# Kernel tuning notes

Measured on AMD Instinct MI355X. Metric: run time of the kernel, lower is better.

Reference implementation:

```python
import math
import jax
import jax.numpy as jnp
from jax import lax

D_MODEL = 1024
BATCH = 4
SEQ = 8192
DEPTH = 2

GRID_W = 64
CTX_LEN = 256
N_EVEN = (DEPTH + 1) // 2
N_ODD = DEPTH // 2
N_MOD = 9
D_FF = 2816
EPS = 1e-6
HEAD_DIM = 64
ROPE_BASE = 10000.0
BLOCK = 128

S5_WIDTH = 512
S5_GROUP = 16
S5_GROUPS = S5_WIDTH // S5_GROUP
S5_STATE = 64
SWA_HEADS = 8
SWA_KV_HEADS = 2
SWA_WINDOW = 128
EVEN_IN = S5_WIDTH + (SWA_HEADS + 2 * SWA_KV_HEADS) * HEAD_DIM
EVEN_MIX = S5_WIDTH + SWA_HEADS * HEAD_DIM

LRU_WIDTH = 512
LRU_BLOCKS = 8
LRU_BLOCK_DIM = LRU_WIDTH // LRU_BLOCKS
CONV_W = 4
LRU_C = 8.0
DIFF_HEADS = 4
DIFF_HALF = HEAD_DIM
DIFF_V = 2 * DIFF_HALF
ODD_IN = 2 * LRU_WIDTH + 3 * DIFF_HEADS * DIFF_V
ODD_MIX = LRU_WIDTH + DIFF_HEADS * DIFF_V


F32 = jnp.float32


def rms_norm(x, g):
    xf = x.astype(F32)
    y = xf * lax.rsqrt(jnp.mean(xf * xf, axis=-1, keepdims=True) + EPS)
    return (y * g.astype(F32)).astype(x.dtype)


def modulate(h, shift, scale):
    return h * (1.0 + scale) + shift


def swiglu(h, w13, w2):
    g, u = jnp.split(h @ w13, 2, axis=-1)
    return (jax.nn.silu(g) * u) @ w2


def axial_rope_tables(n_tokens, dim):
    rows = n_tokens // GRID_W
    row = jnp.repeat(jnp.arange(rows), GRID_W).astype(F32)
    col = jnp.tile(jnp.arange(GRID_W), rows).astype(F32)
    quarter = dim // 4
    inv = ROPE_BASE ** (-jnp.arange(quarter, dtype=F32) / quarter)
    ang = jnp.concatenate([row[:, None] * inv, col[:, None] * inv], axis=-1)
    return jnp.cos(ang), jnp.sin(ang)


def apply_rope(x, cos, sin):
    x1, x2 = jnp.split(x, 2, axis=-1)
    c = cos[None, :, None, :]
    s = sin[None, :, None, :]
    return jnp.concatenate([x1 * c - x2 * s, x1 * s + x2 * c], axis=-1).astype(x.dtype)


def dwconv_centered(x, w, b):
    t = x.shape[1]
    left = CONV_W // 2
    xp = jnp.pad(x, ((0, 0), (left, CONV_W - 1 - left), (0, 0)))
    out = xp[:, 0:t] * w[0]
    for k in range(1, CONV_W):
        out = out + xp[:, k:k + t] * w[k]
    return out + b


def _lin_combine(e1, e2):
    a1, b1 = e1
    a2, b2 = e2
    return a2 * a1, a2 * b1 + b2


def _cplx_combine(e1, e2):
    a1r, a1i, b1r, b1i = e1
    a2r, a2i, b2r, b2i = e2
    return (a2r * a1r - a2i * a1i, a2r * a1i + a2i * a1r,
            a2r * b1r - a2i * b1i + b2r, a2r * b1i + a2i * b1r + b2i)


def linear_scan(a, b, h0, reverse):
    if h0 is not None:
        idx = -1 if reverse else 0
        b = b.at[:, idx].add(a[:, idx] * h0)
    _, h = lax.associative_scan(_lin_combine, (a, b), reverse=reverse, axis=1)
    return h


def _s5_direction(ul, uc, lam_re, lam_im, log_dt, b_re, b_im, c_re, c_im, reverse, need_ctx):
    lam_re = lam_re.astype(F32)
    lam_im = lam_im.astype(F32)
    dt = jnp.exp(log_dt.astype(F32))[:, None]
    mag = jnp.exp(lam_re * dt)
    ar = mag * jnp.cos(lam_im * dt)
    ai = mag * jnp.sin(lam_im * dt)
    den = lam_re * lam_re + lam_im * lam_im
    fr = ((ar - 1.0) * lam_re + ai * lam_im) / den
    fi = (ai * lam_re - (ar - 1.0) * lam_im) / den
    b_re = b_re.astype(F32)
    b_im = b_im.astype(F32)
    bbr = fr[..., None] * b_re - fi[..., None] * b_im
    bbi = fr[..., None] * b_im + fi[..., None] * b_re
    c_re = c_re.astype(F32)
    c_im = c_im.astype(F32)

    def scan(u, h0):
        t = u.shape[1]
        br = jnp.einsum('btgh,gph->btgp', u, bbr)
        bi = jnp.einsum('btgh,gph->btgp', u, bbi)
        a_r = jnp.broadcast_to(ar, (1, t) + ar.shape)
        a_i = jnp.broadcast_to(ai, (1, t) + ai.shape)
        if h0 is not None:
            idx = -1 if reverse else 0
            h0r, h0i = h0
            br = br.at[:, idx].add(ar * h0r - ai * h0i)
            bi = bi.at[:, idx].add(ar * h0i + ai * h0r)
        _, _, hr, hi = lax.associative_scan(_cplx_combine, (a_r, a_i, br, bi), reverse=reverse, axis=1)
        return hr, hi

    def readout(hr, hi):
        return jnp.einsum('btgp,ghp->btgh', hr, c_re) - jnp.einsum('btgp,ghp->btgh', hi, c_im)

    hcr, hci = scan(uc, None)
    end = 0 if reverse else -1
    hlr, hli = scan(ul, (hcr[:, end], hci[:, end]))
    y_ctx = readout(hcr, hci) if need_ctx else None
    return readout(hlr, hli), y_ctx


def s5_mixer(u_lat, u_ctx, lam_re, lam_im, log_dt, b_re, b_im, c_re, c_im, d_skip, glu_w, glu_b, need_ctx):
    bsz, t, w = u_lat.shape
    ul = u_lat.astype(F32).reshape(bsz, t, S5_GROUPS, S5_GROUP)
    uc = u_ctx.astype(F32).reshape(bsz, u_ctx.shape[1], S5_GROUPS, S5_GROUP)
    d = d_skip.astype(F32).reshape(S5_GROUPS, S5_GROUP)
    yl_f, yc_f = _s5_direction(ul, uc, lam_re[0], lam_im[0], log_dt[0], b_re[0], b_im[0], c_re[0], c_im[0], False, need_ctx)
    yl_b, yc_b = _s5_direction(ul, uc, lam_re[1], lam_im[1], log_dt[1], b_re[1], b_im[1], c_re[1], c_im[1], True, need_ctx)

    def glu(y):
        g = jax.nn.gelu(y.reshape(y.shape[0], y.shape[1], w))
        return g * jax.nn.sigmoid(g @ glu_w.astype(F32) + glu_b.astype(F32))

    y_lat = glu(yl_f + yl_b + d * ul).astype(u_lat.dtype)
    y_ctx = glu(yc_f + yc_b + d * uc).astype(u_ctx.dtype) if need_ctx else None
    return y_lat, y_ctx


def swa_attention(q, k, v, kc, vc, sink):
    bsz, s, h, dh = q.shape
    kv = k.shape[2]
    g = h // kv
    l = kc.shape[1]
    nb = s // BLOCK
    scale = dh ** -0.5
    qb = q.reshape(bsz, nb, BLOCK, kv, g, dh)

    def band(t):
        tp = jnp.pad(t, ((0, 0), (BLOCK, BLOCK), (0, 0), (0, 0))).reshape(bsz, nb + 2, BLOCK, kv, dh)
        return jnp.concatenate([tp[:, :-2], tp[:, 1:-1], tp[:, 2:]], axis=2)

    kb, vb = band(k), band(v)
    s_loc = jnp.einsum('bnqkgd,bnjkd->bnkgqj', qb, kb).astype(F32) * scale
    qpos = jnp.arange(BLOCK)[:, None] + BLOCK
    kpos = jnp.arange(3 * BLOCK)[None, :]
    kabs = jnp.arange(nb)[:, None, None] * BLOCK + kpos[None] - BLOCK
    valid = (jnp.abs(qpos - kpos) <= SWA_WINDOW)[None] & (kabs >= 0) & (kabs < s)
    s_loc = jnp.where(valid[None, :, None, None], s_loc, -jnp.inf)
    s_ctx = jnp.einsum('bnqkgd,bckd->bnkgqc', qb, kc).astype(F32) * scale
    s_sink = jnp.broadcast_to(sink.astype(F32).reshape(1, 1, kv, g, 1, 1), (bsz, nb, kv, g, BLOCK, 1))
    p = jax.nn.softmax(jnp.concatenate([s_loc, s_ctx, s_sink], axis=-1), axis=-1)
    p_loc = p[..., :3 * BLOCK].astype(v.dtype)
    p_ctx = p[..., 3 * BLOCK:3 * BLOCK + l].astype(v.dtype)
    o = jnp.einsum('bnkgqj,bnjkd->bnqkgd', p_loc, vb) + jnp.einsum('bnkgqc,bckd->bnqkgd', p_ctx, vc)
    return o.reshape(bsz, s, h * dh)


def ctx_sink_attention(qc, kc, vc, sink):
    bsz, l, h, dh = qc.shape
    kv = kc.shape[2]
    g = h // kv
    qg = qc.reshape(bsz, l, kv, g, dh)
    sc = jnp.einsum('bqkgd,bckd->bkgqc', qg, kc).astype(F32) * dh ** -0.5
    sk = jnp.broadcast_to(sink.astype(F32).reshape(1, kv, g, 1, 1), (bsz, kv, g, l, 1))
    p = jax.nn.softmax(jnp.concatenate([sc, sk], axis=-1), axis=-1)[..., :l]
    o = jnp.einsum('bkgqc,bckd->bqkgd', p.astype(vc.dtype), vc)
    return o.reshape(bsz, l, h * dh)


def even_mixer(h, hc, w_in, w_out, lam_re, lam_im, log_dt, b_re, b_im, c_re, c_im, d_skip, glu_w, glu_b,
               qk_g, sink, cos, sin, need_ctx):
    cuts = [S5_WIDTH, S5_WIDTH + SWA_HEADS * HEAD_DIM, S5_WIDTH + (SWA_HEADS + SWA_KV_HEADS) * HEAD_DIM]

    def split(z):
        bsz, t = z.shape[:2]
        u, q, k, v = jnp.split(z, cuts, axis=-1)
        q = rms_norm(q.reshape(bsz, t, SWA_HEADS, HEAD_DIM), qk_g[0])
        k = rms_norm(k.reshape(bsz, t, SWA_KV_HEADS, HEAD_DIM), qk_g[1])
        v = v.reshape(bsz, t, SWA_KV_HEADS, HEAD_DIM)
        return u, q, k, v

    u, q, k, v = split(h @ w_in)
    uc, qc, kc, vc = split(hc @ w_in)
    q = apply_rope(q, cos, sin)
    k = apply_rope(k, cos, sin)
    ya, ya_c = s5_mixer(u, uc, lam_re, lam_im, log_dt, b_re, b_im, c_re, c_im, d_skip, glu_w, glu_b, need_ctx)
    yb = swa_attention(q, k, v, kc, vc, sink)
    out = jnp.concatenate([ya, yb], axis=-1) @ w_out
    if need_ctx:
        yb_c = ctx_sink_attention(qc, kc, vc, sink)
        out_c = jnp.concatenate([ya_c, yb_c], axis=-1) @ w_out
    else:
        out_c = None
    return out, out_c


def rglru_coeffs(xc, wa, ba, wx, bx, lam):
    bsz, t, w = xc.shape
    xb = xc.reshape(bsz, t, LRU_BLOCKS, LRU_BLOCK_DIM)
    r = jax.nn.sigmoid(jnp.einsum('btnd,nde->btne', xb, wa.astype(F32)).reshape(bsz, t, w) + ba.astype(F32))
    gi = jax.nn.sigmoid(jnp.einsum('btnd,nde->btne', xb, wx.astype(F32)).reshape(bsz, t, w) + bx.astype(F32))
    log_a = -LRU_C * r * jax.nn.softplus(-lam.astype(F32))
    a = jnp.exp(log_a)
# ... rest of the reference not shown
```

## Files before the change

### kernel.hip

```cpp
#include <hip/hip_runtime.h>
#include <hip/hip_cooperative_groups.h>
#include <cstdio>
#include <cstdint>
namespace cg = cooperative_groups;

#define DI __device__ __forceinline__
typedef unsigned short bf16_t;
typedef short bf16x8 __attribute__((ext_vector_type(8)));
typedef short s16x4 __attribute__((ext_vector_type(4)));
typedef float f32x2 __attribute__((ext_vector_type(2)));
typedef float f32x4 __attribute__((ext_vector_type(4)));
typedef float f32x16 __attribute__((ext_vector_type(16)));
typedef unsigned u32x2 __attribute__((ext_vector_type(2)));
typedef unsigned u32x4 __attribute__((ext_vector_type(4)));
typedef __bf16 bf16x2_t __attribute__((ext_vector_type(2)));

constexpr int DM = 1024, NB = 4, SEQ = 8192, CTXL = 256, TL = NB * SEQ, TC = NB * CTXL, TT = TL + TC, DFF = 2816, KEYS = SEQ + CTXL;
constexpr int NMOD = 9, MODW = NMOD * DM;
constexpr int EVEN_IN = 1280, ODD_IN = 2560;
constexpr float EPSN = 1e-6f;
constexpr float LOG2E = 1.4426950408889634f;

constexpr size_t SZ_W13 = (size_t)2 * DFF * DM * 2, SZ_W2 = (size_t)DM * DFF * 2, SZ_FFN = SZ_W13 + SZ_W2;
constexpr size_t OFF_W = 0;
// ... 374 lines not shown
                const float vr = fr * br - fi * bi, vi = fr * bi + fi * br;
                const bf16_t rh = f2bf(vr), ih = f2bf(vi);
                SB_[((size_t)(dg * 4 + 0) * 64 + pp) * 16 + hh] = rh; SB_[((size_t)(dg * 4 + 1) * 64 + pp) * 16 + hh] = f2bf(vr - bf2f(rh));
                SB_[((size_t)(dg * 4 + 2) * 64 + pp) * 16 + hh] = ih; SB_[((size_t)(dg * 4 + 3) * 64 + pp) * 16 + hh] = f2bf(vi - bf2f(ih));
            }
        }
        for (int idx = blockIdx.x * 512 + tid; idx < 2 * 32 * 16 * 128; idx += gridDim.x * 512) {
            const int k = idx & 127, hh = (idx >> 7) & 15, dg = idx >> 11;
            const float v = (k & 1) ? -p.s5_c_im[((size_t)dg * 16 + hh) * 64 + (k >> 1)] : p.s5_c_re[((size_t)dg * 16 + hh) * 64 + (k >> 1)];
            const bf16_t vh = f2bf(v);
            SC_[((size_t)(dg * 2 + 0) * 16 + hh) * 128 + k] = vh; SC_[((size_t)(dg * 2 + 1) * 16 + hh) * 128 + k] = f2bf(v - bf2f(vh));
        }
    }
}

DI void normmod_phase(const int TID, const float* __restrict__ xl, float* __restrict__ xc, const float* __restrict__ g, const float* __restrict__ modl, int i_shift, int i_scale,
                      bf16_t* __restrict__ XN, int nrows, const float* __restrict__ part, int nslice) {
    const int lane = TID & 63, wave = TID >> 6;
    for (int row = blockIdx.x * 8 + wave; row < nrows; row += gridDim.x * 8) {
        const float* xr = row < TL ? xl + (size_t)row * DM : xc + (size_t)(row - TL) * DM;
        const int v = row < TL ? row / SEQ : 4;
        const float* sh = modl + (size_t)v * MODW + i_shift * DM; const float* sc = modl + (size_t)v * MODW + i_scale * DM;
        f32x4 x[4]; float ss = 0.f;
#pragma unroll
        for (int j = 0; j < 4; ++j) x[j] = *(const f32x4*)(xr + 256 * j + 4 * lane);
        if (row >= TL && nslice > 0) {
            for (int sl = 0; sl < nslice; ++sl)
#pragma unroll
                for (int j = 0; j < 4; ++j) x[j] += *(const f32x4*)(part + ((size_t)sl * TC + (row - TL)) * DM + 256 * j + 4 * lane);
#pragma unroll
            for (int j = 0; j < 4; ++j) *(f32x4*)(xc + (size_t)(row - TL) * DM + 256 * j + 4 * lane) = x[j];
        }
#pragma unroll
        for (int j = 0; j < 4; ++j) ss += x[j][0] * x[j][0] + x[j][1] * x[j][1] + x[j][2] * x[j][2] + x[j][3] * x[j][3];
        const float rstd = rsqrtf(wave_sum(ss) * (1.f / DM) + EPSN);
#pragma unroll
        for (int j = 0; j < 4; ++j) {
            const int col = 256 * j + 4 * lane;
            const f32x4 gg = *(const f32x4*)(g + col), s1 = *(const f32x4*)(sc + col), s0 = *(const f32x4*)(sh + col);
            const f32x4 y = (x[j] * rstd * gg) * (s1 + 1.0f) + s0;
            u32x2 w; w.x = pk2(y[0], y[1]); w.y = pk2(y[2], y[3]);
            *(u32x2*)(XN + (size_t)row * DM + col) = w;
        }
    }
}

DI void qkv_post_phase(const int TID, const Params& p, const bf16_t* __restrict__ Z, int ldz, int qcol, int nq, int kcol, int nk, int vcol, int nvh, int dv,
                       const float* __restrict__ gq, const float* __restrict__ gk) {
    extern __shared__ __attribute__((aligned(16))) unsigned char shb[];
    const int tid = TID, lane = tid & 63, wave = tid >> 6;
    bf16_t* Qh = (bf16_t*)(p.ws + OFF_Q); bf16_t* Kh = (bf16_t*)(p.ws + OFF_K); bf16_t* Vt = (bf16_t*)(p.ws + OFF_V);
    const f32x2* ROPE = (const f32x2*)(p.ws + OFF_ROPE);
    {
        const int hsub = lane >> 4, j = lane & 15, ngrp = (nq + nk + 3) >> 2;
        const f32x4 gq4 = *(const f32x4*)(gq + 4 * j) * (0.125f * LOG2E), gk4 = *(const f32x4*)(gk + 4 * j);
        for (int item = blockIdx.x * 8 + wave; item < TT * ngrp; item += gridDim.x * 8) {
            const int row = item / ngrp, hh = (item % ngrp) * 4 + hsub;
            const bool lat = row < TL, valid = hh < nq + nk, isq = hh < nq;
            const int b = lat ? row / SEQ : (row - TL) / CTXL;
            const int key = lat ? row % SEQ : SEQ + (row - TL) % CTXL;
            const int hd = isq ? hh : hh - nq;
            f32x4 x = {0.f, 0.f, 0.f, 0.f};
            if (valid) { const u32x2 w = *(const u32x2*)(Z + (size_t)row * ldz + (isq ? qcol : kcol) + hd * 64 + 4 * j); x = (f32x4){bflo(w.x), bfhi(w.x), bflo(w.y), bfhi(w.y)}; }
            float ss = x[0] * x[0] + x[1] * x[1] + x[2] * x[2] + x[3] * x[3];
            ss += __shfl_xor(ss, 1); ss += __shfl_xor(ss, 2); ss += __shfl_xor(ss, 4); ss += __shfl_xor(ss, 8);
            const float rstd = rsqrtf(ss * (1.f / 64.f) + EPSN);
            f32x4 y = x * rstd * (isq ? gq4 : gk4);
            f32x4 o; o[0] = __shfl_xor(y[0], 8); o[1] = __shfl_xor(y[1], 8); o[2] = __shfl_xor(y[2], 8); o[3] = __shfl_xor(y[3], 8);
            if (lat) {
                const f32x2* cs = ROPE + key * 32 + 4 * (j & 7);
#pragma unroll
                for (int e = 0; e < 4; ++e) { const f32x2 c = cs[e]; y[e] = j < 8 ? y[e] * c[0] - o[e] * c[1] : o[e] * c[1] + y[e] * c[0]; }
            }
            if (valid) {
                bf16_t* dst = (isq ? Qh + ((size_t)(b * nq + hd) * KEYS + key) * 64 : Kh + ((size_t)(b * nk + hd) * KEYS + key) * 64);
                u32x2 w; w.x = pk2(y[0], y[1]); w.y = pk2(y[2], y[3]);
                *(u32x2*)(dst + 4 * j) = w;
            }
        }
    }
    const int vc = nvh * dv, pitch = vc * 2 + 16;
    for (int item = blockIdx.x; item < TT / 64; item += gridDim.x) {
        const int row0 = item * 64;
        const bool lat = row0 < TL;
        const int b = lat ? row0 / SEQ : (row0 - TL) / CTXL;
        const int key0 = lat ? row0 % SEQ : SEQ + (row0 - TL) % CTXL;
        __syncthreads();
        for (int c = tid; c < 64 * (vc / 8); c += 512) {
            const int r = c / (vc / 8), cc = c % (vc / 8);
            *(u32x4*)(shb + r * pitch + cc * 16) = *(const u32x4*)(Z + (size_t)(row0 + r) * ldz + vcol + cc * 8);
        }
        __syncthreads();
        for (int idx = tid; idx < vc * 8; idx += 512) {
            const int tch = idx & 7, col = idx >> 3;
            unsigned short e[8];
#pragma unroll
            for (int k = 0; k < 8; ++k) e[k] = *(const unsigned short*)(shb + (8 * tch + k) * pitch + col * 2);
            u32x4 o; o.x = e[0] | ((unsigned)e[1] << 16); o.y = e[2] | ((unsigned)e[3] << 16); o.z = e[4] | ((unsigned)e[5] << 16); o.w = e[6] | ((unsigned)e[7] << 16);
            const int hd = col / dv, d = col % dv;
            *(u32x4*)(Vt + ((size_t)(b * nvh + hd) * dv + d) * KEYS + key0 + 8 * tch) = o;
        }
    }
}

#define MFMA32(a, b, c) __builtin_amdgcn_mfma_f32_32x32x16_bf16((a), (b), (c), 0, 0, 0)
constexpr int KP = 144, VP = 136;
constexpr int KT_BYTES = 64 * KP;

template <int NDT>
DI void attn_tile(const unsigned char* Kt, const unsigned char* Vtile, const bf16x8 (&qf)[4], f32x16 (&o)[NDT], float& l, float c1, float c2, int r, int h,
                  bool domask, int qk0  ) {
#pragma unroll
    for (int sub = 0; sub < 2; ++sub) {
        f32x16 st;
#pragma unroll
        for (int i = 0; i < 16; ++i) st[i] = -c2;
#pragma unroll
        for (int s = 0; s < 4; ++s) {
            const bf16x8 kf = *(const bf16x8*)(Kt + (32 * sub + r) * KP + (16 * s + 8 * h) * 2);
            st = MFMA32(kf, qf[s], st);
        }
        float pv[16];
#pragma unroll
        for (int i = 0; i < 16; ++i) {
            float e = __builtin_amdgcn_exp2f(st[i]);
            if (domask) { const int dd = qk0 - (32 * sub + (i & 3) + 8 * (i >> 2) + 4 * h); if (dd > 128 || dd < -128) e = 0.f; }
            pv[i] = e; l += e;
        }
        u32x4 w0, w1;
        w0.x = pk2(pv[0], pv[1]); w0.y = pk2(pv[2], pv[3]); w0.z = pk2(pv[4], pv[5]); w0.w = pk2(pv[6], pv[7]);
        w1.x = pk2(pv[8], pv[9]); w1.y = pk2(pv[10], pv[11]); w1.z = pk2(pv[12], pv[13]); w1.w = pk2(pv[14], pv[15]);
        const bf16x8 pf0 = __builtin_bit_cast(bf16x8, w0), pf1 = __builtin_bit_cast(bf16x8, w1);
#pragma unroll
        for (int dt = 0; dt < NDT; ++dt) {
#pragma unroll
            for (int s2 = 0; s2 < 2; ++s2) {
                const unsigned char* vp = Vtile + (32 * dt + r) * VP + (32 * sub + 16 * s2 + 4 * h) * 2;
                const s16x4 lo = *(const s16x4*)vp, hi = *(const s16x4*)(vp + 16);
                const bf16x8 vf = __builtin_shufflevector(lo, hi, 0, 1, 2, 3, 4, 5, 6, 7);
                o[dt] = MFMA32(vf, s2 ? pf1 : pf0, o[dt]);
            }
        }
    }
}

DI void diff_attn_phase(const int TID, const Params& p, bf16_t* __restrict__ MIX, float lam_init) {
    extern __shared__ __attribute__((aligned(16))) unsigned char smb[];
    const int tid = TID, lane = tid & 63, wave = tid >> 6, r = lane & 31, h = lane >> 5, rg = wave & 3, m = wave >> 2;
    const bf16_t* Qh = (const bf16_t*)(p.ws + OFF_Q); const bf16_t* Kh = (const bf16_t*)(p.ws + OFF_K); const bf16_t* Vt = (const bf16_t*)(p.ws + OFF_V);
    const float gqm = wave_max(fabsf(p.diff_qk_g[lane])), gkm = wave_max(fabsf(p.diff_qk_g[64 + lane]));
    const float c1 = 0.125f * LOG2E, c2 = 8.f * gqm * gkm * LOG2E;
    const float lam = expf(wave_sum(p.diff_lam[lane] * p.diff_lam[64 + lane])) - expf(wave_sum(p.diff_lam[128 + lane] * p.diff_lam[192 + lane])) + lam_init;
    constexpr int BUFSZ = 2 * KT_BYTES + 128 * VP;
    for (int unit = blockIdx.x; unit < NB * 4 * (SEQ / 128); unit += gridDim.x) {
        const int b = unit >> 8, rem = unit & 255, qb = rem >> 2, hd = rem & 3;
        bf16x8 qf[4];
        { const bf16_t* qp = Qh + ((size_t)(b * 8 + 2 * hd + m) * KEYS + qb * 128 + rg * 32 + r) * 64;
#pragma unroll
          for (int s = 0; s < 4; ++s) qf[s] = *(const bf16x8*)(qp + 16 * s + 8 * h); }
        const bf16_t* K0g = Kh + (size_t)(b * 8 + 2 * hd) * KEYS * 64;
        const bf16_t* Vg = Vt + (size_t)(b * 4 + hd) * 128 * KEYS;
        f32x16 o[4];
#pragma unroll
        for (int dt = 0; dt < 4; ++dt)
#pragma unroll
            for (int i = 0; i < 16; ++i) o[dt][i] = 0.f;
        float l = 0.f;
        u32x4 pre[4];
        const int kkey = (tid & 511) >> 3, kch = tid & 7;
#define DIFF_LOAD(t) do { const int key0_ = (t) * 64; \
            pre[0] = *(const u32x4*)(K0g + (size_t)(key0_ + kkey) * 64 + kch * 8); \
            pre[1] = *(const u32x4*)(K0g + (size_t)KEYS * 64 + (size_t)(key0_ + kkey) * 64 + kch * 8); \
            pre[2] = *(const u32x4*)(Vg + (size_t)(tid >> 3) * KEYS + key0_ + kch * 8); \
            pre[3] = *(const u32x4*)(Vg + (size_t)((tid >> 3) + 64) * KEYS + key0_ + kch * 8); } while (0)
        DIFF_LOAD(0);
        for (int t = 0; t < KEYS / 64; ++t) {
            unsigned char* buf = smb + (t & 1) * BUFSZ;
            *(u32x4*)(buf + kkey * KP + kch * 16) = pre[0];
            *(u32x4*)(buf + KT_BYTES + kkey * KP + kch * 16) = pre[1];
            { unsigned char* vq = buf + 2 * KT_BYTES + (tid >> 3) * VP + kch * 16;
              *(u32x2*)vq = (u32x2){pre[2].x, pre[2].y}; *(u32x2*)(vq + 8) = (u32x2){pre[2].z, pre[2].w};
              vq += 64 * VP;
              *(u32x2*)vq = (u32x2){pre[3].x, pre[3].y}; *(u32x2*)(vq + 8) = (u32x2){pre[3].z, pre[3].w}; }
            __syncthreads();
            if (t + 1 < KEYS / 64) DIFF_LOAD(t + 1);
            attn_tile<4>(buf + m * KT_BYTES, buf + 2 * KT_BYTES, qf, o, l, c1, c2, r, h, false, 0);
        }
#undef DIFF_LOAD
        l += __shfl_xor(l, 32);
        __syncthreads();
        float* X = (float*)smb;
        if (m == 1) {
            const float inv = lam / l;
#pragma unroll
            for (int dt = 0; dt < 4; ++dt)
#pragma unroll
                for (int i = 0; i < 16; ++i) X[(rg * 64 + lane) * 65 + dt * 16 + i] = o[dt][i] * inv;
        }
        __syncthreads();
        if (m == 0) {
            const float inv = 1.f / l; float ss = 0.f;
#pragma unroll
            for (int dt = 0; dt < 4; ++dt)
#pragma unroll
                for (int i = 0; i < 16; ++i) { const float v = o[dt][i] * inv - X[(rg * 64 + lane) * 65 + dt * 16 + i]; o[dt][i] = v; ss += v * v; }
            ss += __shfl_xor(ss, 32);
            const float rstd = rsqrtf(ss * (1.f / 128.f) + EPSN) * (1.f - lam_init);
            bf16_t* orow = MIX + (size_t)(b * SEQ + qb * 128 + rg * 32 + r) * DM + 512 + hd * 128;
#pragma unroll
            for (int dt = 0; dt < 4; ++dt)
#pragma unroll
                for (int g4 = 0; g4 < 4; ++g4) {
                    const int d = 32 * dt + 8 * g4 + 4 * h;
                    const f32x4 sg = *(const f32x4*)(p.diff_sub_g + d);
                    u32x2 w; w.x = pk2(o[dt][4 * g4] * rstd * sg[0], o[dt][4 * g4 + 1] * rstd * sg[1]); w.y = pk2(o[dt][4 * g4 + 2] * rstd * sg[2], o[dt][4 * g4 + 3] * rstd * sg[3]);
                    *(u32x2*)(orow + d) = w;
                }
        }
        __syncthreads();
    }
}

DI void swa_attn_phase(const int TID, const Params& p, bf16_t* __restrict__ MIX) {
    extern __shared__ __attribute__((aligned(16))) unsigned char smb[];
    const int tid = TID, lane = tid & 63, wave = tid >> 6, r = lane & 31, h = lane >> 5, rg = wave & 3, hh = wave >> 2;
    const bf16_t* Qh = (const bf16_t*)(p.ws + OFF_Q); const bf16_t* Kh = (const bf16_t*)(p.ws + OFF_K); const bf16_t* Vt = (const bf16_t*)(p.ws + OFF_V);
    const float gqm = wave_max(fabsf(p.swa_qk_g[lane])), gkm = wave_max(fabsf(p.swa_qk_g[64 + lane]));
    const float mb = 8.f * gqm * gkm, c1 = 0.125f * LOG2E, c2 = mb * LOG2E;
    constexpr int BUFSZ = KT_BYTES + 64 * VP;
    constexpr int NLAT = NB * (SEQ / 128) * 4, NCTX = NB * (CTXL / 128) * 4;
    const int G_ = (int)gridDim.x, nlat_it = (NLAT + G_ - 1) / G_, nctx_it = G_ >= NCTX ? 1 : (NCTX + G_ - 1) / G_;
    for (int it = 0; it < nlat_it + nctx_it; ++it) {
        int unit;
        if (it < nlat_it) { unit = (int)blockIdx.x + it * G_; if (unit >= NLAT) continue; }
        else {
            const int cb = G_ >= NCTX ? (int)blockIdx.x - (G_ - NCTX) : (int)blockIdx.x + (it - nlat_it) * G_;
            if (cb < 0 || cb >= NCTX) continue;
            unit = NLAT + cb;
        }
        const bool cq = unit >= NLAT;
        int b, qb, kv, pr;
        if (!cq) { b = unit >> 8; const int rem = unit & 255; qb = rem >> 2; kv = (rem >> 1) & 1; pr = rem & 1; }
        else { const int u2 = unit - NLAT; b = u2 >> 3; const int rem = u2 & 7; qb = rem >> 2; kv = (rem >> 1) & 1; pr = rem & 1; }
        const int head = 4 * kv + 2 * pr + hh;
        const int qpos = qb * 128 + rg * 32 + r;
        bf16x8 qf[4];
        { const bf16_t* qp = Qh + ((size_t)(b * 8 + head) * KEYS + (cq ? SEQ : 0) + qpos) * 64;
#pragma unroll
          for (int s = 0; s < 4; ++s) qf[s] = *(const bf16x8*)(qp + 16 * s + 8 * h); }
        const bf16_t* Kg = Kh + (size_t)(b * 2 + kv) * KEYS * 64;
        const bf16_t* Vg = Vt + (size_t)(b * 2 + kv) * 64 * KEYS;
        const int tlo = cq ? 0 : max(0, 2 * qb - 2), thi = cq ? -1 : min(SEQ / 64 - 1, 2 * qb + 3), nloc = thi - tlo + 1, ntile = nloc + CTXL / 64;
        f32x16 o[2];
#pragma unroll
        for (int dt = 0; dt < 2; ++dt)
#pragma unroll
            for (int i = 0; i < 16; ++i) o[dt][i] = 0.f;
        float l = 0.f;
        u32x4 pre[2];
        const int kkey = tid >> 3, kch = tid & 7;
#define SWA_TI(i) ((i) < nloc ? tlo + (i) : SEQ / 64 + ((i) - nloc))
#define SWA_LOAD(i) do { const int key0_ = SWA_TI(i) * 64; \
            pre[0] = *(const u32x4*)(Kg + (size_t)(key0_ + kkey) * 64 + kch * 8); \
            pre[1] = *(const u32x4*)(Vg + (size_t)kkey * KEYS + key0_ + kch * 8); } while (0)
        SWA_LOAD(0);
        for (int t = 0; t < ntile; ++t) {
            unsigned char* buf = smb + (t & 1) * BUFSZ;
            *(u32x4*)(buf + kkey * KP + kch * 16) = pre[0];
            { unsigned char* vq = buf + KT_BYTES + kkey * VP + kch * 16;
              *(u32x2*)vq = (u32x2){pre[1].x, pre[1].y}; *(u32x2*)(vq + 8) = (u32x2){pre[1].z, pre[1].w}; }
            __syncthreads();
            if (t + 1 < ntile) SWA_LOAD(t + 1);
            const int key0t = SWA_TI(t) * 64, qlo = qb * 128 + rg * 32;
            if (!(t < nloc && (key0t > qlo + 31 + 128 || key0t + 63 < qlo - 128)))
                attn_tile<2>(buf, buf + KT_BYTES, qf, o, l, c1, c2, r, h, t < nloc, qpos - key0t);
        }
#undef SWA_LOAD
#undef SWA_TI
        l += __shfl_xor(l, 32);
        l += __builtin_amdgcn_exp2f((p.swa_sink[head] - mb) * LOG2E);
        const float inv = 1.f / l;
        bf16_t* orow = MIX + (size_t)(cq ? TL + b * CTXL + qpos : b * SEQ + qpos) * DM + 512 + head * 64;
#pragma unroll
        for (int dt = 0; dt < 2; ++dt)
#pragma unroll
            for (int g4 = 0; g4 < 4; ++g4) {
                const int d = 32 * dt + 8 * g4 + 4 * h;
                u32x2 w; w.x = pk2(o[dt][4 * g4] * inv, o[dt][4 * g4 + 1] * inv); w.y = pk2(o[dt][4 * g4 + 2] * inv, o[dt][4 * g4 + 3] * inv);
                *(u32x2*)(orow + d) = w;
            }
        __syncthreads();
    }
}

DI float fma_s(float a, float b, float c) { float r; asm volatile("v_fma_f32 %0, %1, %2, %3" : "=v"(r) : "v"(a), "v"(b), "v"(c)); return r; }
DI void cmad(float& xr, float& xi, float ar, float ai, float br, float bi) {
    const float nr = fma_s(-xi, ai, fma_s(xr, ar, br)), ni = fma_s(xi, ar, fma_s(xr, ai, bi));
    xr = nr; xi = ni;
}
template <bool FWD, int Q> DI void s5_quad(const f32x16& br, const f32x16& bi, float ar, float ai, float& Br, float& Bi) {
    constexpr int i0 = FWD ? 4 * Q : 4 * Q + 3, st = FWD ? 1 : -1;
    Br = br[i0]; Bi = bi[i0];
// ... 5 lines not shown
    const bf16_t* bp = SBq + (size_t)(pt * 32 + r) * 16 + 8 * h;
    bur = MFMA32(af, *(const bf16x8*)(bp), bur); bur = MFMA32(af, *(const bf16x8*)(bp + 1024), bur);
    bui = MFMA32(af, *(const bf16x8*)(bp + 2048), bui); bui = MFMA32(af, *(const bf16x8*)(bp + 3072), bui);
    float one; asm volatile("v_mov_b32 %0, 1.0" : "=v"(one));
#pragma unroll
    for (int i = 0; i < 16; ++i) { bur[i] *= one; bui[i] *= one; }
}
DI f32x2* s5_cin(unsigned char* ws, int b, int dir, int g) { return (f32x2*)(ws + (dir ? OFF_V : OFF_K) + SZ_QKV / 4) + (size_t)(b * 32 + g) * 264 * 64; }
DI void s5_chunk(int item, int& b, int& g, int& ck, int& row0) {
    ck = item % 264; g = (item / 264) & 31; b = item / (264 * 32);
    row0 = ck < 8 ? TL + b * CTXL + ck * 32 : b * SEQ + (ck - 8) * 32;
}
DI void s5_passA(const int TID, const Params& p, const bf16_t* __restrict__ Z) {
    const int lane = TID & 63, wave = TID >> 6, r = lane & 31, h = lane >> 5;
    const f32x2* SAp = (const f32x2*)(p.ws + OFF_S5A); const bf16_t* SBp = (const bf16_t*)(p.ws + OFF_S5B); f32x2* ST = (f32x2*)(p.ws + OFF_ST);
    for (int item = blockIdx.x * 8 + wave; item < NB * 32 * 264; item += gridDim.x * 8) {
        int b, g, ck, row0; s5_chunk(item, b, g, ck, row0);
        const bf16x8 af = *(const bf16x8*)(Z + (size_t)(row0 + r) * EVEN_IN + g * 16 + 8 * h);
        static_for<0, 2>([&](auto dc) {
            constexpr int dir = decltype(dc)::value;
            static_for<0, 2>([&](auto pc) {
                constexpr int pt = decltype(pc)::value;
                f32x16 bur, bui;
                s5_bu(SBp + (size_t)(dir * 32 + g) * 4096, af, pt, r, h, bur, bui);
                const f32x2 A = SAp[(dir * 32 + g) * 64 + pt * 32 + r];
                float a2r = A[0] * A[0] - A[1] * A[1], a2i = 2.f * A[0] * A[1];
                const float a4r = a2r * a2r - a2i * a2i, a4i = 2.f * a2r * a2i, a8r = a4r * a4r - a4i * a4i, a8i = 2.f * a4r * a4i;
                float Er = 0.f, Ei = 0.f;
                static_for<0, 4>([&](auto kc) {
                    constexpr int q = dir ? 3 - decltype(kc)::value : decltype(kc)::value;
                    float Br, Bi; s5_quad<dir == 0, q>(bur, bui, A[0], A[1], Br, Bi);
                    const float Pr = __shfl_xor(Br, 32), Pi = __shfl_xor(Bi, 32);
                    const bool own_first = (dir == 0) ? (h == 0) : (h == 1);
                    float fr = own_first ? Br : Pr, fi = own_first ? Bi : Pi; const float sr = own_first ? Pr : Br, si = own_first ? Pi : Bi;
                    cmad(fr, fi, a4r, a4i, sr, si);
                    cmad(Er, Ei, a8r, a8i, fr, fi);
                });
                if (h == 0) ST[((size_t)((b * 2 + dir) * 32 + g) * 264 + ck) * 64 + pt * 32 + r] = (f32x2){Er, Ei};
            });
        });
    }
}
DI void s5_passB(const int TID, const Params& p) {
    const f32x2* SAp = (const f32x2*)(p.ws + OFF_S5A); f32x2* ST = (f32x2*)(p.ws + OFF_ST);
    for (int idx = blockIdx.x * 512 + TID; idx < NB * 2 * 32 * 64; idx += gridDim.x * 512) {
        const int pp = idx & 63, bdg = idx >> 6, dir = (bdg >> 5) & 1;
        const f32x2 A = SAp[(bdg & 63) * 64 + pp];
        float ar = A[0], ai = A[1];
#pragma unroll
        for (int q = 0; q < 5; ++q) { const float nr = ar * ar - ai * ai; ai = 2.f * ar * ai; ar = nr; }
        float sr = 0.f, si = 0.f;
        const f32x2* e0 = ST + (size_t)bdg * 264 * 64 + pp;
        f32x2* c0 = s5_cin(p.ws, bdg >> 6, dir, bdg & 31) + pp;
        for (int v0 = 0; v0 < 264; v0 += 44) {
            f32x2 E[44];
#pragma unroll
            for (int k = 0; k < 44; ++k) { const int v = v0 + k; const int ck = dir == 0 ? v : (v < 8 ? 7 - v : 263 - (v - 8)); E[k] = e0[(size_t)ck * 64]; }
#pragma unroll
            for (int k = 0; k < 44; ++k) {
                const int v = v0 + k; const int ck = dir == 0 ? v : (v < 8 ? 7 - v : 263 - (v - 8));
                c0[(size_t)ck * 64] = (f32x2){sr, si};
                cmad(sr, si, ar, ai, E[k][0], E[k][1]);
            }
        }
    }
}
constexpr int HSP = 272;
DI void s5_passC(const int TID, const Params& p, const bf16_t* __restrict__ Z, bf16_t* __restrict__ G) {
    extern __shared__ __attribute__((aligned(16))) unsigned char smb[];
    const int lane = TID & 63, wave = TID >> 6, r = lane & 31, h = lane >> 5, c16 = lane & 15, kg = lane >> 4;
    unsigned char* Hs = smb + wave * (32 * HSP);
    const f32x2* SAp = (const f32x2*)(p.ws + OFF_S5A); const bf16_t* SBp = (const bf16_t*)(p.ws + OFF_S5B); const bf16_t* SCp = (const bf16_t*)(p.ws + OFF_S5C);
    const f32x2* ST = (const f32x2*)(p.ws + OFF_ST);
    for (int item = blockIdx.x * 8 + wave; item < NB * 32 * 264; item += gridDim.x * 8) {
        int b, g, ck, row0; s5_chunk(item, b, g, ck, row0);
        const bf16x8 af = *(const bf16x8*)(Z + (size_t)(row0 + r) * EVEN_IN + g * 16 + 8 * h);
        f32x4 yacc[2] = {{0.f, 0.f, 0.f, 0.f}, {0.f, 0.f, 0.f, 0.f}};
        static_for<0, 2>([&](auto dc) {
            constexpr int dir = decltype(dc)::value;
            static_for<0, 2>([&](auto pc) {
                constexpr int pt = decltype(pc)::value;
                f32x16 bur, bui;
                s5_bu(SBp + (size_t)(dir * 32 + g) * 4096, af, pt, r, h, bur, bui);
                const f32x2 A = SAp[(dir * 32 + g) * 64 + pt * 32 + r];
                float a2r = A[0] * A[0] - A[1] * A[1], a2i = 2.f * A[0] * A[1];
                const float a4r = a2r * a2r - a2i * a2i, a4i = 2.f * a2r * a2i, a8r = a4r * a4r - a4i * a4i, a8i = 2.f * a4r * a4i;
                const f32x2 cin = s5_cin(p.ws, b, dir, g)[(size_t)ck * 64 + pt * 32 + r];
                float Sr = cin[0], Si = cin[1];
                static_for<0, 4>([&](auto kc) {
                    constexpr int q = dir ? 3 - decltype(kc)::value : decltype(kc)::value;
                    float Br, Bi; s5_quad<dir == 0, q>(bur, bui, A[0], A[1], Br, Bi);
                    const float Pr = __shfl_xor(Br, 32), Pi = __shfl_xor(Bi, 32);
                    const bool own_first = (dir == 0) ? (h == 0) : (h == 1);
                    float er = Sr, ei = Si;
                    if (!own_first) cmad(er, ei, a4r, a4i, Pr, Pi);
                    float fr = own_first ? Br : Pr, fi = own_first ? Bi : Pi; const float sr = own_first ? Pr : Br, si = own_first ? Pi : Bi;
                    cmad(fr, fi, a4r, a4i, sr, si);
                    cmad(Sr, Si, a8r, a8i, fr, fi);
                    static_for<0, 4>([&](auto jc) {
                        constexpr int i = dir ? 4 * q + 3 - decltype(jc)::value : 4 * q + decltype(jc)::value;
                        cmad(er, ei, A[0], A[1], bur[i], bui[i]);
                        *(unsigned*)(Hs + (8 * (i >> 2) + 4 * h + (i & 3)) * HSP + (pt * 32 + r) * 4) = pk2(er, ei);
                    });
                });
            });
            LDS_FENCE();
            const bf16_t* cp = SCp + (size_t)(dir * 32 + g) * 2 * 16 * 128 + (size_t)c16 * 128 + 8 * kg;
#pragma unroll
            for (int tt = 0; tt < 2; ++tt)
#pragma unroll
                for (int ks = 0; ks < 4; ++ks) {
                    const bf16x8 hf = *(const bf16x8*)(Hs + (16 * tt + c16) * HSP + (32 * ks + 8 * kg) * 2);
// ... 63 lines not shown
        a[i] = av; bq[i] = __builtin_amdgcn_sqrtf(fmaxf(fmaf(-av, av, 1.f), 0.f)) * (gi * xcv[i]);
    }
}
template <bool FWD, int Q> DI void lru_quad(const float (&a)[16], const float (&bq)[16], float& A, float& B) {
    constexpr int i0 = FWD ? 4 * Q : 4 * Q + 3, st = FWD ? 1 : -1;
    A = a[i0] * a[i0 + st] * a[i0 + 2 * st] * a[i0 + 3 * st];
    B = ((bq[i0] * a[i0 + st] + bq[i0 + st]) * a[i0 + 2 * st] + bq[i0 + 2 * st]) * a[i0 + 3 * st] + bq[i0 + 3 * st];
}
DI void lru_passA(const int TID, const Params& p, const bf16_t* __restrict__ Z) {
    extern __shared__ __attribute__((aligned(16))) unsigned char smb[];
    const int lane = TID & 63, wave = TID >> 6, r = lane & 31, h = lane >> 5;
    unsigned char* WL = smb; float* CW = (float*)(smb + 5 * 64 * WLP);
    f32x2* SUM = (f32x2*)(p.ws + OFF_ST);
    const int n = blockIdx.x & 7;
    __syncthreads();
    lru_load_wl(TID, p, n, WL, CW);
    __syncthreads();
    for (int item = (blockIdx.x >> 3) * 8 + wave; item < NB * 264; item += (gridDim.x >> 3) * 8) {
        asm volatile("" ::: "memory");
        const int b = item / 264, ck = item % 264;
        const int seq_len = ck < 8 ? CTXL : SEQ, t0 = ck < 8 ? ck * 32 : (ck - 8) * 32, rowbase = ck < 8 ? TL + b * CTXL : b * SEQ;
        bf16x8 af[4];
        lru_afrag(Z + (size_t)rowbase * ODD_IN + 512 + n * 64, t0 + r, seq_len, CW, h, af);
        static_for<0, 2>([&](auto etc) {
            constexpr int et = decltype(etc)::value;
            const int ch = n * 64 + et * 32 + r;
            f32x16 pre[5];
            lru_pre(WL, af, et, r, h, pre);
            static_for<0, 2>([&](auto dc) {
                constexpr int dir = decltype(dc)::value;
                float a[16], bq[16];
                lru_gates(pre[2 * dir], pre[2 * dir + 1], pre[4], p.lru_ba[dir * 512 + ch], p.lru_bx[dir * 512 + ch], log1pf(__expf(-p.lru_lam[dir * 512 + ch])), a, bq);
                float P = 1.f, E = 0.f;
                static_for<0, 4>([&](auto kc) {
                    constexpr int q = dir ? 3 - decltype(kc)::value : decltype(kc)::value;
                    float A, B;
                    lru_quad<dir == 0, q>(a, bq, A, B);
                    const float Ap = __shfl_xor(A, 32), Bp = __shfl_xor(B, 32);
                    const bool own_first = (dir == 0) ? (h == 0) : (h == 1);
                    const float fA = own_first ? A : Ap, fB = own_first ? B : Bp, sA = own_first ? Ap : A, sB = own_first ? Bp : B;
                    const float pA = fA * sA, pB = sA * fB + sB;
                    E = pA * E + pB; P *= pA;
                });
                if (h == 0) SUM[((size_t)(b * 2 + dir) * 264 + ck) * 512 + ch] = (f32x2){P, E};
            });
        });
    }
}
DI void lru_passB(const int TID, const Params& p) {
    const f32x2* SUM = (const f32x2*)(p.ws + OFF_ST); float* LC = (float*)(p.ws + OFF_LCIN);
    for (int idx = blockIdx.x * 512 + TID; idx < NB * 2 * 512; idx += gridDim.x * 512) {
        const int ch = idx & 511, bd = idx >> 9, dir = bd & 1;
        float s = 0.f;
        for (int v0 = 0; v0 < 264; v0 += 44) {
            f32x2 pe[44];
#pragma unroll
            for (int k = 0; k < 44; ++k) { const int v = v0 + k; const int ck = dir == 0 ? v : (v < 8 ? 7 - v : 263 - (v - 8)); pe[k] = SUM[((size_t)bd * 264 + ck) * 512 + ch]; }
#pragma unroll
            for (int k = 0; k < 44; ++k) { const int v = v0 + k; const int ck = dir == 0 ? v : (v < 8 ? 7 - v : 263 - (v - 8)); LC[((size_t)bd * 264 + ck) * 512 + ch] = s; s = pe[k][0] * s + pe[k][1]; }
        }
    }
}
DI void lru_passC(const int TID, const Params& p, const bf16_t* __restrict__ Z, bf16_t* __restrict__ MIX) {
    extern __shared__ __attribute__((aligned(16))) unsigned char smb[];
    const int lane = TID & 63, wave = TID >> 6, r = lane & 31, h = lane >> 5;
    unsigned char* WL = smb; float* CW = (float*)(smb + 5 * 64 * WLP);
    const float* LC = (const float*)(p.ws + OFF_LCIN);
    const int n = blockIdx.x & 7;
    __syncthreads();
    lru_load_wl(TID, p, n, WL, CW);
    __syncthreads();
    for (int item = (blockIdx.x >> 3) * 8 + wave; item < NB * 256; item += (gridDim.x >> 3) * 8) {
        asm volatile("" ::: "memory");
        const int b = item >> 8, j = item & 255, ck = 8 + j, t0 = j * 32;
        bf16x8 af[4];
        lru_afrag(Z + (size_t)b * SEQ * ODD_IN + 512 + n * 64, t0 + r, SEQ, CW, h, af);
        static_for<0, 2>([&](auto etc) {
            constexpr int et = decltype(etc)::value;
            const int ch = n * 64 + et * 32 + r;
            f32x16 pre[5];
            lru_pre(WL, af, et, r, h, pre);
            float y[16];
            static_for<0, 2>([&](auto dc) {
                constexpr int dir = decltype(dc)::value;
                float a[16], bq[16];
                lru_gates(pre[2 * dir], pre[2 * dir + 1], pre[4], p.lru_ba[dir * 512 + ch], p.lru_bx[dir * 512 + ch], log1pf(__expf(-p.lru_lam[dir * 512 + ch])), a, bq);
                float S = LC[((size_t)(b * 2 + dir) * 264 + ck) * 512 + ch];
                static_for<0, 4>([&](auto kc) {
                    constexpr int q = dir ? 3 - decltype(kc)::value : decltype(kc)::value;
                    float A, B;
                    lru_quad<dir == 0, q>(a, bq, A, B);
                    const float Ap = __shfl_xor(A, 32), Bp = __shfl_xor(B, 32);
                    const bool own_first = (dir == 0) ? (h == 0) : (h == 1);
                    float s = own_first ? S : Ap * S + Bp;
                    const float fA = own_first ? A : Ap, fB = own_first ? B : Bp, sA = own_first ? Ap : A, sB = own_first ? Bp : B;
                    S = (fA * sA) * S + (sA * fB + sB);
                    static_for<0, 4>([&](auto jc) {
                        constexpr int i = dir ? 4 * q + 3 - decltype(jc)::value : 4 * q + decltype(jc)::value;
                        s = a[i] * s + bq[i];
                        if (dir == 0) y[i] = s; else y[i] += s;
                    });
                });
            });
#pragma unroll
            for (int i = 0; i < 16; ++i) {
                const size_t row = (size_t)b * SEQ + t0 + 8 * (i >> 2) + 4 * h + (i & 3);
                const float gz = bf2f(Z[row * ODD_IN + ch]);
                MIX[row * DM + ch] = f2bf(y[i] * gelu_tanh(gz));
            }
        });
    }
}

constexpr int NPHASE = 26;
#ifndef MK_RPT
#define MK_RPT 0ull
#endif
#define RPT(bit, ...) do { __VA_ARGS__; if ((MK_RPT >> (bit)) & 1ull) { __syncthreads(); __VA_ARGS__; } } while (0)
DI void run_phase(const int TID, const Params& p, int ph) {
    if (ph == 0) { RPT(0, prologue_phase(TID, p)); return; }
    const int l = ph >= 14 ? 1 : 0;
    int s = l ? ph - 13 : ph;
    if (l && s >= 9) s += 1;
    const int rb = 16 * l;
    unsigned char* ws = p.ws;
    float* ctxx = (float*)(ws + OFF_CTXX);
    const float* modl = (const float*)(ws + OFF_MOD) + (size_t)l * 5 * MODW;
    bf16_t* XN = (bf16_t*)(ws + OFF_XN); bf16_t* H = (bf16_t*)(ws + OFF_H); bf16_t* G = (bf16_t*)(ws + OFF_G);
    const bool first = (l == 0 && s <= 3);
    const float* srcL = first ? p.x : p.out; const float* srcC = ctxx;
    (void)srcC;
    const int nrows = (l == 1 && s >= 10) ? TL : TT;
    const int f = s >= 11 ? 1 : 0;
    const bf16_t* W13 = (const bf16_t*)(ws + OFF_W + (size_t)(l * 2 + f) * SZ_FFN);
    const bf16_t* W2 = (const bf16_t*)(ws + OFF_W + (size_t)(l * 2 + f) * SZ_FFN + SZ_W13);
    switch (s) {
    case 1: case 4: case 11: {
        const int gi = s == 1 ? 0 : (s == 4 ? 1 : 2);
        const int nsl = (l == 0 && s == 1) ? 0 : (s == 11 ? 4 : 11);
        normmod_phase(TID, srcL, ctxx, p.norm_g + (size_t)(l * 3 + gi) * DM, modl, 3 * gi, 3 * gi + 1, XN, nrows, (const float*)(ws + OFF_Q), nsl);
    } break;
    case 2: case 12: { EpiSwiglu e{H}; RPT(rb + s, gemm_phase(TID, XN, W13, nrows, 2 * DFF, DM, e)); } break;
    case 3: case 13: case 10: {
        const float* gbase = modl + (s == 3 ? 2 : (s == 13 ? 8 : 5)) * DM; const float coef = s == 10 ? 1.0f : 0.5f;
        EpiResid e{srcL, srcC, p.out, ctxx, gbase, coef};
        EpiPartial ea{(float*)(ws + OFF_Q), gbase + (size_t)4 * MODW, coef};
        const bf16_t* Wo = (const bf16_t*)(ws + (l ? OFF_ODOUT : OFF_EVOUT));
        if (s == 10) { gemm_phase(TID, XN, Wo, TL, DM, DM, e); if (nrows == TT) gemm_phase(TID, XN + (size_t)TL * DM, Wo, TC, DM, DM, ea, 4); }
        else { gemm_phase(TID, H, W2, TL, DM, DFF, e); if (nrows == TT) gemm_phase(TID, H + (size_t)TL * DFF, W2, TC, DM, DFF, ea, 11); }
    } break;
    case 5: {
        EpiStoreBf16 e{H, l ? ODD_IN : EVEN_IN};
        RPT(rb + s, gemm_phase(TID, XN, (const bf16_t*)(ws + (l ? OFF_ODIN : OFF_EVIN)), TT, l ? ODD_IN : EVEN_IN, DM, e));
    } break;
    case 6:
        if (l == 0) { RPT(6, qkv_post_phase(TID, p, H, EVEN_IN, 512, 8, 1024, 2, 1152, 2, 64, p.swa_qk_g, p.swa_qk_g + 64)); __syncthreads(); RPT(14, s5_passA(TID, p, H)); }
        else { RPT(22, qkv_post_phase(TID, p, H, ODD_IN, 1024, 8, 1536, 8, 2048, 4, 128, p.diff_qk_g, p.diff_qk_g + 64)); __syncthreads(); RPT(30, lru_passA(TID, p, H)); }
        break;
    case 7:
        if (l == 0) { s5_passB(TID, p); RPT(7, swa_attn_phase(TID, p, XN)); }
        else { lru_passB(TID, p); RPT(23, diff_attn_phase(TID, p, XN, 0.8f - 0.6f * 0.74081822068171788f)); }
        break;
    case 8:
        if (l == 0) RPT(8, s5_passC(TID, p, H, G)); else RPT(24, lru_passC(TID, p, H, XN));
        break;
    case 9: { EpiGlu e{G, p.s5_glu_b, XN}; RPT(9, gemm_phase(TID, G, (const bf16_t*)(ws + OFF_GLUW), TT, 512, 512, e)); } break;
    default: break;
    }
}

DI int mk_tid(int wv) { int l; asm volatile("v_mbcnt_lo_u32_b32 %0, -1, 0\n\tv_mbcnt_hi_u32_b32 %0, -1, %0" : "=v"(l)); return wv * 64 + l; }
#define XB_TMO      128
#define XB_XCNT(j)  (256  + 64 * (j))
#define XB_XSUB(j)  (1280 + 64 * (j))
#define XB_XGEN(j)  (2304 + 64 * (j))
#define XB_TOP      3328
#define XB_TOPGEN   3392
#define XCD_BAR_WORDS 3456
#define XB_SPIN_CAP (1u << 22)
#define LAS __attribute__((address_space(3)))
DI unsigned xb_ld(unsigned* p) { return __hip_atomic_load(p, __ATOMIC_RELAXED, __HIP_MEMORY_SCOPE_AGENT); }
DI unsigned xb_add(unsigned* p, unsigned v) { return __hip_atomic_fetch_add(p, v, __ATOMIC_RELAXED, __HIP_MEMORY_SCOPE_AGENT); }
DI unsigned xb_xcc_id() { return (unsigned)__builtin_amdgcn_s_getreg((3 << 11) | 20) & 0xFu; }
#define XB_SPIN(cond, bar) do { unsigned _sp = 0; while (cond) { __builtin_amdgcn_s_sleep(1); \
    if ((++_sp & 255u) == 0u) { if (xb_ld(&(bar)[XB_TMO])) break; if (_sp > XB_SPIN_CAP) { atomicAdd(&(bar)[XB_TMO], 1u); break; } } } } while (0)
DI void xcd_barrier_complete(unsigned* bar, unsigned x, unsigned& nloc, unsigned& nx) {
    const unsigned G = gridDim.x;
    unsigned sum, cnt, mine, sp = 0u;
    for (;;) {
        sum = 0u; cnt = 0u; mine = 0u;
#pragma unroll
        for (unsigned j = 0; j < 16; ++j) { const unsigned c = xb_ld(&bar[XB_XCNT(j)]); sum += c; cnt += (c > 0u) ? 1u : 0u; mine = (j == x) ? c : mine; }
        if (sum == G) break;
        __builtin_amdgcn_s_sleep(1);
        if ((++sp & 255u) == 0u) { if (xb_ld(&bar[XB_TMO])) break; if (sp > XB_SPIN_CAP) { atomicAdd(&bar[XB_TMO], 1u); break; } }
    }
    nloc = mine > 0u ? mine : 1u; nx = cnt > 0u ? cnt : 1u;
}
DI void xcd_barrier(unsigned* bar, int tid) {
    extern __shared__ __attribute__((aligned(16))) unsigned char smx[];
    volatile LAS unsigned* st = (volatile LAS unsigned*)(smx + 131072);
    asm volatile("s_waitcnt vmcnt(0)" ::: "memory");
    __syncthreads();
    if (tid == 0) {
        const unsigned x = xb_xcc_id();
        __builtin_amdgcn_s_waitcnt(0);
        unsigned nloc = st[0], nx = st[1];
        if (nloc == 0u) { xcd_barrier_complete(bar, x, nloc, nx); st[0] = nloc; st[1] = nx; }
        const unsigned old = xb_add(&bar[XB_XSUB(x)], 1u);
        const unsigned gen = old / nloc;
        if (old + 1u == (gen + 1u) * nloc) {
            __builtin_amdgcn_fence(__ATOMIC_RELEASE, "agent");
            asm volatile("s_waitcnt vmcnt(0)" ::: "memory");
            const unsigned og = xb_add(&bar[XB_TOP], 1u);
// ... 71 lines not shown
```

Baseline: 4.969 ms.

## Fuse Q norm and RoPE into attention loads, drop Q staging pass

The QKV post-processing phase now handles only K heads. Each attention phase (SWA and differential) reads raw Q straight from the projection output and applies RMS-norm, gain scaling and axial RoPE in registers through a new helper. This removes a full write and re-read of the Q buffer and shrinks the post phase. The SWA work distribution is also simplified to a plain strided loop, and the scan chunk sizes in the S5 and LRU pass B are reduced, which lowers register pressure but issues loads in smaller batches.

New measurement: 4.868 ms (median of 2 runs). 1.02x faster.

```diff
diff --git a/kernel.hip b/kernel.hip
--- a/kernel.hip
+++ b/kernel.hip
@@ -450,10 +450,10 @@
     bf16_t* Qh = (bf16_t*)(p.ws + OFF_Q); bf16_t* Kh = (bf16_t*)(p.ws + OFF_K); bf16_t* Vt = (bf16_t*)(p.ws + OFF_V);
     const f32x2* ROPE = (const f32x2*)(p.ws + OFF_ROPE);
     {
-        const int hsub = lane >> 4, j = lane & 15, ngrp = (nq + nk + 3) >> 2;
+        const int hsub = lane >> 4, j = lane & 15, ngrp = (nk + 3) >> 2;
         const f32x4 gq4 = *(const f32x4*)(gq + 4 * j) * (0.125f * LOG2E), gk4 = *(const f32x4*)(gk + 4 * j);
         for (int item = blockIdx.x * 8 + wave; item < TT * ngrp; item += gridDim.x * 8) {
-            const int row = item / ngrp, hh = (item % ngrp) * 4 + hsub;
+            const int row = item / ngrp, hh = nq + (item % ngrp) * 4 + hsub;
             const bool lat = row < TL, valid = hh < nq + nk, isq = hh < nq;
             const int b = lat ? row / SEQ : (row - TL) / CTXL;
             const int key = lat ? row % SEQ : SEQ + (row - TL) % CTXL;
@@ -542,7 +542,39 @@
     }
 }
 
-DI void diff_attn_phase(const int TID, const Params& p, bf16_t* __restrict__ MIX, float lam_init) {
+DI void load_q_frags(const bf16_t* __restrict__ zq, const float* __restrict__ gq, const f32x2* __restrict__ rope, int h, bf16x8 (&qf)[4]) {
+    float x[4][8]; float ss = 0.f;
+#pragma unroll
+    for (int s = 0; s < 4; ++s) {
+        const u32x4 w = *(const u32x4*)(zq + 16 * s + 8 * h);
+        x[s][0] = bflo(w.x); x[s][1] = bfhi(w.x); x[s][2] = bflo(w.y); x[s][3] = bfhi(w.y); x[s][4] = bflo(w.z); x[s][5] = bfhi(w.z); x[s][6] = bflo(w.w); x[s][7] = bfhi(w.w);
+#pragma unroll
+        for (int j = 0; j < 8; ++j) ss += x[s][j] * x[s][j];
+    }
+    ss += __shfl_xor(ss, 32);
+    const float rstd = rsqrtf(ss * (1.f / 64.f) + EPSN);
+#pragma unroll
+    for (int s = 0; s < 4; ++s)
+#pragma unroll
+        for (int j = 0; j < 8; ++j) x[s][j] = x[s][j] * rstd * (gq[16 * s + 8 * h + j] * (0.125f * LOG2E));
+    if (rope) {
+#pragma unroll
+        for (int s = 0; s < 2; ++s)
+#pragma unroll
+            for (int j = 0; j < 8; ++j) {
+                const f32x2 c = rope[16 * s + 8 * h + j];
+                const float a = x[s][j], bq = x[s + 2][j];
+                x[s][j] = a * c[0] - bq * c[1]; x[s + 2][j] = a * c[1] + bq * c[0];
+            }
+    }
+#pragma unroll
+    for (int s = 0; s < 4; ++s) {
+        u32x4 w; w.x = pk2(x[s][0], x[s][1]); w.y = pk2(x[s][2], x[s][3]); w.z = pk2(x[s][4], x[s][5]); w.w = pk2(x[s][6], x[s][7]);
+        qf[s] = __builtin_bit_cast(bf16x8, w);
+    }
+}
+
+DI void diff_attn_phase(const int TID, const Params& p, const bf16_t* __restrict__ Z, bf16_t* __restrict__ MIX, float lam_init) {
     extern __shared__ __attribute__((aligned(16))) unsigned char smb[];
     const int tid = TID, lane = tid & 63, wave = tid >> 6, r = lane & 31, h = lane >> 5, rg = wave & 3, m = wave >> 2;
     const bf16_t* Qh = (const bf16_t*)(p.ws + OFF_Q); const bf16_t* Kh = (const bf16_t*)(p.ws + OFF_K); const bf16_t* Vt = (const bf16_t*)(p.ws + OFF_V);
@@ -553,9 +585,8 @@
     for (int unit = blockIdx.x; unit < NB * 4 * (SEQ / 128); unit += gridDim.x) {
         const int b = unit >> 8, rem = unit & 255, qb = rem >> 2, hd = rem & 3;
         bf16x8 qf[4];
-        { const bf16_t* qp = Qh + ((size_t)(b * 8 + 2 * hd + m) * KEYS + qb * 128 + rg * 32 + r) * 64;
-#pragma unroll
-          for (int s = 0; s < 4; ++s) qf[s] = *(const bf16x8*)(qp + 16 * s + 8 * h); }
+        { const int qpos_ = qb * 128 + rg * 32 + r;
+          load_q_frags(Z + (size_t)(b * SEQ + qpos_) * ODD_IN + 1024 + (2 * hd + m) * 64, p.diff_qk_g, (const f32x2*)(p.ws + OFF_ROPE) + qpos_ * 32, h, qf); }
         const bf16_t* K0g = Kh + (size_t)(b * 8 + 2 * hd) * KEYS * 64;
         const bf16_t* Vg = Vt + (size_t)(b * 4 + hd) * 128 * KEYS;
         f32x16 o[4];
@@ -619,7 +650,7 @@
     }
 }
 
-DI void swa_attn_phase(const int TID, const Params& p, bf16_t* __restrict__ MIX) {
+DI void swa_attn_phase(const int TID, const Params& p, const bf16_t* __restrict__ Z, bf16_t* __restrict__ MIX) {
     extern __shared__ __attribute__((aligned(16))) unsigned char smb[];
     const int tid = TID, lane = tid & 63, wave = tid >> 6, r = lane & 31, h = lane >> 5, rg = wave & 3, hh = wave >> 2;
     const bf16_t* Qh = (const bf16_t*)(p.ws + OFF_Q); const bf16_t* Kh = (const bf16_t*)(p.ws + OFF_K); const bf16_t* Vt = (const bf16_t*)(p.ws + OFF_V);
@@ -627,15 +658,7 @@
     const float mb = 8.f * gqm * gkm, c1 = 0.125f * LOG2E, c2 = mb * LOG2E;
     constexpr int BUFSZ = KT_BYTES + 64 * VP;
     constexpr int NLAT = NB * (SEQ / 128) * 4, NCTX = NB * (CTXL / 128) * 4;
-    const int G_ = (int)gridDim.x, nlat_it = (NLAT + G_ - 1) / G_, nctx_it = G_ >= NCTX ? 1 : (NCTX + G_ - 1) / G_;
-    for (int it = 0; it < nlat_it + nctx_it; ++it) {
-        int unit;
-        if (it < nlat_it) { unit = (int)blockIdx.x + it * G_; if (unit >= NLAT) continue; }
-        else {
-            const int cb = G_ >= NCTX ? (int)blockIdx.x - (G_ - NCTX) : (int)blockIdx.x + (it - nlat_it) * G_;
-            if (cb < 0 || cb >= NCTX) continue;
-            unit = NLAT + cb;
-        }
+    for (int unit = blockIdx.x; unit < NLAT + NCTX; unit += gridDim.x) {
         const bool cq = unit >= NLAT;
         int b, qb, kv, pr;
         if (!cq) { b = unit >> 8; const int rem = unit & 255; qb = rem >> 2; kv = (rem >> 1) & 1; pr = rem & 1; }
@@ -643,9 +666,7 @@
         const int head = 4 * kv + 2 * pr + hh;
         const int qpos = qb * 128 + rg * 32 + r;
         bf16x8 qf[4];
-        { const bf16_t* qp = Qh + ((size_t)(b * 8 + head) * KEYS + (cq ? SEQ : 0) + qpos) * 64;
-#pragma unroll
-          for (int s = 0; s < 4; ++s) qf[s] = *(const bf16x8*)(qp + 16 * s + 8 * h); }
+        load_q_frags(Z + (size_t)(cq ? TL + b * CTXL + qpos : b * SEQ + qpos) * EVEN_IN + 512 + head * 64, p.swa_qk_g, cq ? (const f32x2*)nullptr : (const f32x2*)(p.ws + OFF_ROPE) + qpos * 32, h, qf);
         const bf16_t* Kg = Kh + (size_t)(b * 2 + kv) * KEYS * 64;
         const bf16_t* Vg = Vt + (size_t)(b * 2 + kv) * 64 * KEYS;
         const int tlo = cq ? 0 : max(0, 2 * qb - 2), thi = cq ? -1 : min(SEQ / 64 - 1, 2 * qb + 3), nloc = thi - tlo + 1, ntile = nloc + CTXL / 64;
@@ -757,12 +778,12 @@
         float sr = 0.f, si = 0.f;
         const f32x2* e0 = ST + (size_t)bdg * 264 * 64 + pp;
         f32x2* c0 = s5_cin(p.ws, bdg >> 6, dir, bdg & 31) + pp;
-        for (int v0 = 0; v0 < 264; v0 += 44) {
-            f32x2 E[44];
-#pragma unroll
-            for (int k = 0; k < 44; ++k) { const int v = v0 + k; const int ck = dir == 0 ? v : (v < 8 ? 7 - v : 263 - (v - 8)); E[k] = e0[(size_t)ck * 64]; }
-#pragma unroll
-            for (int k = 0; k < 44; ++k) {
+        for (int v0 = 0; v0 < 264; v0 += 12) {
+            f32x2 E[12];
+#pragma unroll
+            for (int k = 0; k < 12; ++k) { const int v = v0 + k; const int ck = dir == 0 ? v : (v < 8 ? 7 - v : 263 - (v - 8)); E[k] = e0[(size_t)ck * 64]; }
+#pragma unroll
+            for (int k = 0; k < 12; ++k) {
                 const int v = v0 + k; const int ck = dir == 0 ? v : (v < 8 ? 7 - v : 263 - (v - 8));
                 c0[(size_t)ck * 64] = (f32x2){sr, si};
                 cmad(sr, si, ar, ai, E[k][0], E[k][1]);
@@ -932,12 +953,12 @@
     for (int idx = blockIdx.x * 512 + TID; idx < NB * 2 * 512; idx += gridDim.x * 512) {
         const int ch = idx & 511, bd = idx >> 9, dir = bd & 1;
         float s = 0.f;
-        for (int v0 = 0; v0 < 264; v0 += 44) {
-            f32x2 pe[44];
-#pragma unroll
-            for (int k = 0; k < 44; ++k) { const int v = v0 + k; const int ck = dir == 0 ? v : (v < 8 ? 7 - v : 263 - (v - 8)); pe[k] = SUM[((size_t)bd * 264 + ck) * 512 + ch]; }
-#pragma unroll
-            for (int k = 0; k < 44; ++k) { const int v = v0 + k; const int ck = dir == 0 ? v : (v < 8 ? 7 - v : 263 - (v - 8)); LC[((size_t)bd * 264 + ck) * 512 + ch] = s; s = pe[k][0] * s + pe[k][1]; }
+        for (int v0 = 0; v0 < 264; v0 += 24) {
+            f32x2 pe[24];
+#pragma unroll
+            for (int k = 0; k < 24; ++k) { const int v = v0 + k; const int ck = dir == 0 ? v : (v < 8 ? 7 - v : 263 - (v - 8)); pe[k] = SUM[((size_t)bd * 264 + ck) * 512 + ch]; }
+#pragma unroll
+            for (int k = 0; k < 24; ++k) { const int v = v0 + k; const int ck = dir == 0 ? v : (v < 8 ? 7 - v : 263 - (v - 8)); LC[((size_t)bd * 264 + ck) * 512 + ch] = s; s = pe[k][0] * s + pe[k][1]; }
         }
     }
 }
@@ -1038,8 +1059,8 @@
         else { RPT(22, qkv_post_phase(TID, p, H, ODD_IN, 1024, 8, 1536, 8, 2048, 4, 128, p.diff_qk_g, p.diff_qk_g + 64)); __syncthreads(); RPT(30, lru_passA(TID, p, H)); }
         break;
     case 7:
-        if (l == 0) { s5_passB(TID, p); RPT(7, swa_attn_phase(TID, p, XN)); }
-        else { lru_passB(TID, p); RPT(23, diff_attn_phase(TID, p, XN, 0.8f - 0.6f * 0.74081822068171788f)); }
+        if (l == 0) { s5_passB(TID, p); RPT(7, swa_attn_phase(TID, p, H, XN)); }
+        else { lru_passB(TID, p); RPT(23, diff_attn_phase(TID, p, H, XN, 0.8f - 0.6f * 0.74081822068171788f)); }
         break;
     case 8:
         if (l == 0) RPT(8, s5_passC(TID, p, H, G)); else RPT(24, lru_passC(TID, p, H, XN));
```
